# Kernel tuning notes

Measured on AMD Instinct MI355X. Metric: run time of the kernel, lower is better.

Reference implementation:

```python
"""Two-layer hybrid streaming-encoder trunk with parallel gated token mixers.

Each layer applies a sandwich-normalised mixing sub-layer, a sandwich-normalised
SwiGLU sub-layer and a gated per-layer input embedding. The mixing sub-layer
uses one combined input projection whose columns are split among three
chunk-causal mixers and three per-channel merge gates:
  A) gMLP spatial gating unit over 128-position blocks (8 head groups, each with
     a 128x128 position-mixing matrix under a block-causal CHUNK=64 mask),
  B) Conformer convolution module (GLU -> causal depthwise conv width 31 ->
     LayerNorm -> swish -> pointwise projection),
  C) PoolFormer-style multi-scale trailing mean pooling (windows 2/4/8/16 on
     four channel groups, cumulative-sum form, minus identity) with a per-group
     linear map and per-channel scale.
Each branch is projected to D_MODEL, the three are merged by sigmoid gates
computed from the normalised input, and one output projection follows.

Inputs:  x (BATCH, SEQ, D_MODEL) float32, p (DEPTH, BATCH, SEQ, 256) float32,
         per-layer parameters stacked along a leading DEPTH axis.
Output:  (BATCH, SEQ, D_MODEL).
"""
import jax, jax.numpy as jnp
from jax import lax

D_MODEL = 1024
BATCH = 2
SEQ = 8192
DEPTH = 2

CHUNK = 64
PLE_DIM = 256
EPS = 1e-6

D_SGU = 1024
SGU_BLOCK = 128
SGU_HEADS = 8
SGU_HEAD_DIM = D_SGU // SGU_HEADS

D_CONV = 1024
CONV_WIDTH = 31

D_POOL = 1024
POOL_WINDOWS = (2, 4, 8, 16)
POOL_GROUPS = len(POOL_WINDOWS)
POOL_GROUP_DIM = D_POOL // POOL_GROUPS

N_BRANCH = 3
D_IN = 2 * D_SGU + 2 * D_CONV + D_POOL + N_BRANCH * D_MODEL
SPLITS = (2 * D_SGU, 2 * D_SGU + 2 * D_CONV, 2 * D_SGU + 2 * D_CONV + D_POOL)

D_FF = -(-8 * D_MODEL // (3 * 256)) * 256


def rms_norm(x, g):
    xf = x.astype(jnp.float32)
    y = xf * lax.rsqrt(jnp.mean(xf * xf, axis=-1, keepdims=True) + EPS)
    return (y * g.astype(jnp.float32)).astype(x.dtype)


def layer_norm(x, g, b):
    xf = x.astype(jnp.float32)
    mu = jnp.mean(xf, axis=-1, keepdims=True)
    xc = xf - mu
    var = jnp.mean(xc * xc, axis=-1, keepdims=True)
    y = xc * lax.rsqrt(var + EPS) * g.astype(jnp.float32) + b.astype(jnp.float32)
    return y.astype(x.dtype)


def sgu_mask():
    c = jnp.arange(SGU_BLOCK) // CHUNK
    return c[None, :] <= c[:, None]


def spatial_gating(z, w_s, b_s, g_v, b_v):
    u, v = jnp.split(z, 2, axis=-1)
    v = layer_norm(v, g_v, b_v)
    bsz, s, _ = v.shape
    nb = s // SGU_BLOCK
    v = v.reshape(bsz, nb, SGU_BLOCK, SGU_HEADS, SGU_HEAD_DIM)
    w = jnp.where(sgu_mask()[None], w_s, jnp.zeros_like(w_s))
    mixed = jnp.einsum('hij,bnjhc->bnihc', w, v) + b_s.T[None, None, :, :, None]
    return u * mixed.reshape(bsz, s, D_SGU)


def conformer_conv(z, w_dw, b_dw, g_ln, b_ln):
    a, gate = jnp.split(z, 2, axis=-1)
    h = a * jax.nn.sigmoid(gate)
    h = lax.conv_general_dilated(
        h, w_dw, window_strides=(1,), padding=((CONV_WIDTH - 1, 0),),
        dimension_numbers=('NWC', 'WIO', 'NWC'),
        feature_group_count=D_CONV) + b_dw
    h = layer_norm(h, g_ln, b_ln)
    return jax.nn.silu(h)


def multiscale_pool(z, w_pool, s_pool):
    bsz, s, _ = z.shape
    zf = z.astype(jnp.float32)
    cs = jnp.cumsum(zf, axis=1)
    t = jnp.arange(1, s + 1, dtype=jnp.float32)
    outs = []
    for gi, w in enumerate(POOL_WINDOWS):
        sl = slice(gi * POOL_GROUP_DIM, (gi + 1) * POOL_GROUP_DIM)
        c = cs[..., sl]
        prev = jnp.pad(c[:, :s - w], ((0, 0), (w, 0), (0, 0)))
        cnt = jnp.minimum(t, float(w))[None, :, None]
        outs.append((c - prev) / cnt - zf[..., sl])
    pooled = jnp.stack(outs, axis=2).astype(z.dtype)
    mixed = jnp.einsum('bsgc,gcd->bsgd', pooled, w_pool)
    return mixed.reshape(bsz, s, D_POOL) * s_pool


def setup_inputs(seed: int = 0) -> dict:
    key = jax.random.key(seed)
    ks = jax.random.split(key, 32)
    f32 = jnp.float32

    def nrm(k, shape, scale):
        return jax.random.normal(k, shape, f32) * scale

    def gain(k, shape):
        return 1.0 + 0.05 * jax.random.normal(k, shape, f32)

    L = DEPTH
    return {
        "x": nrm(ks[0], (BATCH, SEQ, D_MODEL), 1.0),
        "p": nrm(ks[1], (DEPTH, BATCH, SEQ, PLE_DIM), 1.0),
        "g_mix_pre": gain(ks[2], (L, D_MODEL)),
        "w_in": nrm(ks[3], (L, D_MODEL, D_IN), D_MODEL ** -0.5),
        "w_sgu_s": nrm(ks[4], (L, SGU_HEADS, SGU_BLOCK, SGU_BLOCK), SGU_BLOCK ** -0.5),
        "b_sgu_s": 1.0 + 0.1 * jax.random.normal(ks[5], (L, SGU_HEADS, SGU_BLOCK), f32),
        "g_sgu_v": gain(ks[6], (L, D_SGU)),
        "b_sgu_v": nrm(ks[7], (L, D_SGU), 0.02),
        "w_sgu_out": nrm(ks[8], (L, D_SGU, D_MODEL), D_SGU ** -0.5),
        "w_dw": nrm(ks[9], (L, CONV_WIDTH, 1, D_CONV), CONV_WIDTH ** -0.5),
        "b_dw": nrm(ks[10], (L, D_CONV), 0.02),
        "g_conv_ln": gain(ks[11], (L, D_CONV)),
        "b_conv_ln": nrm(ks[12], (L, D_CONV), 0.02),
        "w_conv_out": nrm(ks[13], (L, D_CONV, D_MODEL), D_CONV ** -0.5),
        "w_pool": nrm(ks[14], (L, POOL_GROUPS, POOL_GROUP_DIM, POOL_GROUP_DIM), POOL_GROUP_DIM ** -0.5),
        "s_pool": 1.0 + 0.1 * jax.random.normal(ks[15], (L, D_POOL), f32),
        "w_pool_out": nrm(ks[16], (L, D_POOL, D_MODEL), D_POOL ** -0.5),
        "w_out": nrm(ks[17], (L, D_MODEL, D_MODEL), D_MODEL ** -0.5),
        "g_mix_post": gain(ks[18], (L, D_MODEL)),
        "g_ffn_pre": gain(ks[19], (L, D_MODEL)),
        "w_ffn_in": nrm(ks[20], (L, D_MODEL, 2 * D_FF), D_MODEL ** -0.5),
        "w_ffn_out": nrm(ks[21], (L, D_FF, D_MODEL), D_FF ** -0.5),
        "g_ffn_post": gain(ks[22], (L, D_MODEL)),
        "w_ple": nrm(ks[23], (L, PLE_DIM, D_MODEL), PLE_DIM ** -0.5),
        "w_ple_gate": nrm(ks[24], (L, D_MODEL, D_MODEL), D_MODEL ** -0.5),
    }


def reference(x, p, g_mix_pre, w_in, w_sgu_s, b_sgu_s, g_sgu_v, b_sgu_v, w_sgu_out,
              w_dw, b_dw, g_conv_ln, b_conv_ln, w_conv_out, w_pool, s_pool, w_pool_out,
              w_out, g_mix_post, g_ffn_pre, w_ffn_in, w_ffn_out, g_ffn_post,
              w_ple, w_ple_gate):
    h = x
    bsz, s, _ = x.shape
    for i in range(DEPTH):
        hn = rms_norm(h, g_mix_pre[i])
        proj = hn @ w_in[i]
        z_sgu, z_conv, z_pool, z_gate = jnp.split(proj, SPLITS, axis=-1)

        br_a = spatial_gating(jax.nn.gelu(z_sgu), w_sgu_s[i], b_sgu_s[i],
                              g_sgu_v[i], b_sgu_v[i]) @ w_sgu_out[i]
        br_b = conformer_conv(z_conv, w_dw[i], b_dw[i],
                              g_conv_ln[i], b_conv_ln[i]) @ w_conv_out[i]
        br_c = multiscale_pool(z_pool, w_pool[i], s_pool[i]) @ w_pool_out[i]

        gates = jax.nn.sigmoid(z_gate).reshape(bsz, s, N_BRANCH, D_MODEL)
        merged = gates[:, :, 0] * br_a + gates[:, :, 1] * br_b + gates[:, :, 2] * br_c
        h = h + rms_norm(merged @ w_out[i], g_mix_post[i])

        hn = rms_norm(h, g_ffn_pre[i])
        f_gate, f_up = jnp.split(hn @ w_ffn_in[i], 2, axis=-1)
        f = (jax.nn.silu(f_gate) * f_up) @ w_ffn_out[i]
        h = h + rms_norm(f, g_ffn_post[i])

        h = h + jax.nn.sigmoid(h @ w_ple_gate[i]) * (p[i] @ w_ple[i])
    return h
```

## Files before the change

kernel.hip:

```cpp
#include <hip/hip_runtime.h>
#include <cstdio>
#include <cstdint>

#ifndef MK_ONE_LAUNCH
#define MK_ONE_LAUNCH 1
#endif

namespace pg8 {
#define PG8_LAS __attribute__((address_space(3)))
typedef unsigned short bf16_t;
typedef short bf16x8 __attribute__((ext_vector_type(8)));
typedef float f32x4 __attribute__((ext_vector_type(4)));
typedef unsigned u32x4 __attribute__((ext_vector_type(4)));
constexpr int BM = 256, BK = 64, HALF = 128, HTB = HALF * BK * 2, STAGE_BYTES = 8 * HTB, NXCD = 8, WGM = 8;

__host__ __device__ __forceinline__ int lds_byte(int r, int c) { const int st = (r >> 4) * 2 + (c >> 5), rr = r & 15, cc = c & 31, ob = rr * 64 + cc * 2; return st * 1024 + (ob ^ (((ob >> 9) & 1) << 5)); }
__host__ __device__ __forceinline__ void stage_rc(int b, int& R, int& C) { const int st = b / 1024, sb = b % 1024, swz = sb ^ (((sb >> 9) & 1) << 5); R = (st >> 1) * 16 + swz / 64; C = (st & 1) * 32 + (swz % 64) / 2; }
__host__ __device__ __forceinline__ int perm32(int rho) { const int n = rho >> 4, i = rho & 15; return 8 * (i >> 2) + 4 * n + (i & 3); }

struct Unit { int pm, pn; };
struct Gemm { const bf16_t* A0; const bf16_t* A1; const bf16_t* A2; const bf16_t* Bt; int lda, ldb, M, N, K, a_pn_off; };

struct StaticOrder {
    int nM, nN, nwg, G, c;
    __host__ __device__ void init(int M, int N, int G_, int c_) { nM = M / BM; nN = N / BM; nwg = nM * nN; G = G_; c = c_; }
    __host__ __device__ bool next(int i, Unit& u) const {
        const long L = (long)i * G + c; if (L >= nwg) return false;
        int wgid = (int)L; { const int q = nwg / NXCD, r = nwg % NXCD, xcd = wgid % NXCD, off = wgid / NXCD; wgid = (xcd < r ? xcd * (q + 1) : r * (q + 1) + (xcd - r) * q) + off; }
        const int nig = WGM * nN, gid = wgid / nig, fm = gid * WGM, gsz = (nM - fm) < WGM ? (nM - fm) : WGM;
        u.pm = fm + ((wgid % nig) % gsz); u.pn = (wgid % nig) / gsz; return true;
    }
};

__device__ __forceinline__ unsigned cvt_pk_bf16(float lo, float hi) { unsigned r; asm volatile("v_cvt_pk_bf16_f32 %0, %1, %2" : "=v"(r) : "v"(lo), "v"(hi)); return r; }
__device__ __forceinline__ u32x4 pack8(const f32x4& a, const f32x4& b) { u32x4 w; w.x = cvt_pk_bf16(a[0], a[1]); w.y = cvt_pk_bf16(a[2], a[3]); w.z = cvt_pk_bf16(b[0], b[1]); w.w = cvt_pk_bf16(b[2], b[3]); return w; }
__device__ __forceinline__ void unpack8(const u32x4& w, f32x4& a, f32x4& b) {
    a[0] = __uint_as_float(w.x << 16); a[1] = __uint_as_float(w.x & 0xffff0000u); a[2] = __uint_as_float(w.y << 16); a[3] = __uint_as_float(w.y & 0xffff0000u);
    b[0] = __uint_as_float(w.z << 16); b[1] = __uint_as_float(w.z & 0xffff0000u); b[2] = __uint_as_float(w.w << 16); b[3] = __uint_as_float(w.w & 0xffff0000u); }
__device__ __forceinline__ float sigmoidf_fast(float x) { return __builtin_amdgcn_rcpf(1.0f + __builtin_amdgcn_exp2f(-1.4426950409f * x)); }
__device__ __forceinline__ float gelu_tanh(float x) { return x * sigmoidf_fast(1.5957691216f * x * (1.0f + 0.044715f * x * x)); }
__device__ __forceinline__ f32x4 sig4(f32x4 v) { f32x4 o; o[0] = sigmoidf_fast(v[0]); o[1] = sigmoidf_fast(v[1]); o[2] = sigmoidf_fast(v[2]); o[3] = sigmoidf_fast(v[3]); return o; }
__device__ __forceinline__ f32x4 gelu4(f32x4 v) { f32x4 o; o[0] = gelu_tanh(v[0]); o[1] = gelu_tanh(v[1]); o[2] = gelu_tanh(v[2]); o[3] = gelu_tanh(v[3]); return o; }

typedef f32x4 Acc[2][2][4][2];

struct EpiG1a {
    static constexpr bool PERM = true, AFTER_DRAIN = false;
    bf16_t *U, *V, *HC, *ZP; const float* rs;
    __device__ __forceinline__ void mid(Acc&, const Unit&, int, int, int, int, int) const {}
    __device__ __forceinline__ void operator()(const Acc& acc, const Unit& u, int wr, int wc, int fr, int fq) const {
        const int row0 = u.pm * BM + wr * 64 + fr, pn = u.pn;
        if (pn < 8) {
            bf16_t* base = (pn < 4 ? U : V) + (pn & 3) * 256 + wc * 32 + 8 * fq;
#pragma unroll
            for (int ai = 0; ai < 2; ++ai)
#pragma unroll
                for (int m = 0; m < 4; ++m) { const int row = row0 + ai * HALF + m * 16; const float r = rs[row]; bf16_t* rowp = base + (size_t)row * 1024;
#pragma unroll
                    for (int bj = 0; bj < 2; ++bj) { const f32x4 v0 = gelu4(acc[ai][bj][m][0] * r), v1 = gelu4(acc[ai][bj][m][1] * r); *(u32x4*)(rowp + bj * HALF) = pack8(v0, v1); } }
        } else if (pn < 16) {
            bf16_t* base = HC + (pn - 8) * 128 + wc * 32 + 8 * fq;
#pragma unroll
            for (int ai = 0; ai < 2; ++ai)
#pragma unroll
                for (int m = 0; m < 4; ++m) { const int row = row0 + ai * HALF + m * 16; const float r = rs[row]; bf16_t* rowp = base + (size_t)row * 1024;
                    const f32x4 v0 = (acc[ai][0][m][0] * r) * sig4(acc[ai][1][m][0] * r), v1 = (acc[ai][0][m][1] * r) * sig4(acc[ai][1][m][1] * r);
                    *(u32x4*)(rowp) = pack8(v0, v1); }
        } else {
            bf16_t* base = ZP + (pn - 16) * 256 + wc * 32 + 8 * fq;
#pragma unroll
            for (int ai = 0; ai < 2; ++ai)
#pragma unroll
                for (int m = 0; m < 4; ++m) { const int row = row0 + ai * HALF + m * 16; const float r = rs[row]; bf16_t* rowp = base + (size_t)row * 1024;
#pragma unroll
                    for (int bj = 0; bj < 2; ++bj) { const f32x4 v0 = acc[ai][bj][m][0] * r, v1 = acc[ai][bj][m][1] * r; *(u32x4*)(rowp + bj * HALF) = pack8(v0, v1); } }
        }
    }
};
struct EpiGate {
    static constexpr bool PERM = true, AFTER_DRAIN = false;
    bf16_t* G; const float* rs; size_t tstride;
    __device__ __forceinline__ void mid(Acc&, const Unit&, int, int, int, int, int) const {}
    __device__ __forceinline__ void operator()(const Acc& acc, const Unit& u, int wr, int wc, int fr, int fq) const {
        const int row0 = u.pm * BM + wr * 64 + fr;
        bf16_t* base = G + (size_t)(u.pn >> 2) * tstride + (u.pn & 3) * 256 + wc * 32 + 8 * fq;
#pragma unroll
        for (int ai = 0; ai < 2; ++ai)
#pragma unroll
            for (int m = 0; m < 4; ++m) { const int row = row0 + ai * HALF + m * 16; const float r = rs[row]; bf16_t* rowp = base + (size_t)row * 1024;
#pragma unroll
                for (int bj = 0; bj < 2; ++bj) { const f32x4 v0 = sig4(acc[ai][bj][m][0] * r), v1 = sig4(acc[ai][bj][m][1] * r); *(u32x4*)(rowp + bj * HALF) = pack8(v0, v1); } }
    }
// ... 177 lines not shown
    }
    PG8_WAIT_V(0);
    if constexpr (!ALIGN_EPI) { if (wr == 0) PG8_BAR; }
    PG8_BAR;
#undef PG8_SA
#undef PG8_SB
#undef PG8_STAGE
#undef PG8_LDA
#undef PG8_LDB
#undef PG8_MMA
#undef PG8_WAIT_V
#undef PG8_WAIT_L
#undef PG8_BAR
#undef PG8_SCHED
}
}

constexpr int NWAVES = 8;
constexpr int BATCH = 2, SEQ = 8192, D = 1024, M = BATCH * SEQ, DEPTH = 2, PLED = 256, DFF = 2816, NIN = 8192;
constexpr float EPS = 1e-6f;
constexpr int N_IN = 25;
enum { I_X = 0, I_P, I_GMIXPRE, I_WIN, I_WSGUS, I_BSGUS, I_GSGUV, I_BSGUV, I_WSGUOUT, I_WDW, I_BDW, I_GCONVLN, I_BCONVLN, I_WCONVOUT, I_WPOOL, I_SPOOL, I_WPOOLOUT,
       I_WOUT, I_GMIXPOST, I_GFFNPRE, I_WFFNIN, I_WFFNOUT, I_GFFNPOST, I_WPLE, I_WPLEGATE };

constexpr size_t MiB = 1u << 20, KiB = 1024;
constexpr size_t WS_CTL = 0, CTL_ZERO_BYTES = 256 * KiB;
constexpr size_t WS_W = 1 * MiB;
constexpr size_t WS_W1A = WS_W, WS_W1B = WS_W + 10 * MiB, WS_WMIX = WS_W + 16 * MiB, WS_WOUT = WS_W + 22 * MiB, WS_WF1 = WS_W + 24 * MiB, WS_WF2 = WS_W + 35 * MiB,
                 WS_WPG = WS_WF2 + (size_t)D * DFF * 2, WS_WPLE = WS_WPG + 2 * MiB, WS_WPL = WS_WPLE + 512 * KiB, WS_WSGU = WS_WPL + 512 * KiB;
static_assert(WS_WSGU + 256 * KiB <= 45 * MiB, "weight region");
constexpr size_t SLOT = 32 * MiB;
constexpr size_t WS_HB0 = 45 * MiB, WS_S0 = WS_HB0 + SLOT, WS_S1 = WS_S0 + SLOT, WS_S2 = WS_S1 + SLOT, WS_S3 = WS_S2 + SLOT, WS_S4 = WS_S3 + SLOT, WS_S5 = WS_S4 + SLOT;
constexpr size_t WS_MISC = WS_S5 + SLOT;
constexpr size_t WS_RS = WS_MISC, WS_RS2 = WS_MISC + 64 * KiB, WS_VST = WS_MISC + 128 * KiB;
constexpr size_t WS_END = WS_MISC + 2 * MiB;
static_assert(WS_END <= 284508160ull, "workspace map exceeds the guaranteed d_ws size");

constexpr int RING_BYTES = 131072;
constexpr int LDSCTL_OFF = RING_BYTES, MISC_OFF = LDSCTL_OFF + 320;
constexpr int LDS_BYTES = 147456;

#define GAS __attribute__((address_space(1)))
#define LAS __attribute__((address_space(3)))
typedef unsigned short bf16;
typedef unsigned v4u __attribute__((ext_vector_type(4)));
typedef unsigned v2u __attribute__((ext_vector_type(2)));
typedef float f32x4 __attribute__((ext_vector_type(4)));
typedef float f32x2 __attribute__((ext_vector_type(2)));
typedef GAS unsigned gu32;
#define RLX_AGENT __ATOMIC_RELAXED, __HIP_MEMORY_SCOPE_AGENT
#define LDS_WAIT() asm volatile("s_waitcnt lgkmcnt(0)" ::: "memory")
#define VM_WAIT() asm volatile("s_waitcnt vmcnt(0)" ::: "memory")
__device__ __forceinline__ unsigned f2bf(float f) { unsigned u = __builtin_bit_cast(unsigned, f); return (u + 0x7fffu + ((u >> 16) & 1u)) >> 16; }
__device__ __forceinline__ unsigned pk2(float lo, float hi) { return f2bf(lo) | (f2bf(hi) << 16); }
__device__ __forceinline__ float bflo(unsigned w) { return __uint_as_float(w << 16); }
__device__ __forceinline__ float bfhi(unsigned w) { return __uint_as_float(w & 0xffff0000u); }

#define XB_TMO      128
#define XB_XCNT(j)  (256  + 64 * (j))
#define XB_XSUB(j)  (1280 + 64 * (j))
#define XB_XGEN(j)  (2304 + 64 * (j))
#define XB_TOP      3328
#define XB_TOPGEN   3392
#define XCD_BAR_WORDS 3456
#define XB_SPIN_CAP (1u << 22)
constexpr int CW_BAR = 4096;
__device__ __forceinline__ unsigned xb_ld(unsigned* p)              { return __hip_atomic_load(p, __ATOMIC_RELAXED, __HIP_MEMORY_SCOPE_AGENT); }
// ... 129 lines not shown
    for (int k = 0; k < 31; ++k) w[k] = *(const f32x2*)(wdw + k * D + c0);
    const f32x2 bd = *(const f32x2*)(F.in[I_BDW] + l * D + c0);
    f32x2 acc[8];
#pragma unroll
    for (int o = 0; o < 8; ++o) acc[o] = bd;
#pragma unroll
    for (int r = 0; r < 38; ++r) {
        f32x2 x = {0.f, 0.f};
        if (tpos0 - 30 + r >= 0) { const unsigned v = *(const unsigned*)(HC + (size_t)(t0 - 30 + r) * D + c0); x.x = bflo(v); x.y = bfhi(v); }
#pragma unroll
        for (int o = 0; o < 8; ++o) { const int k = r - o; if (k >= 0 && k <= 30) acc[o] += w[k] * x; }
    }
    LAS float* red = (LAS float*)F.lds;
    float p[16];
#pragma unroll
    for (int o = 0; o < 8; ++o) { p[2 * o] = wave_sum(acc[o].x + acc[o].y); p[2 * o + 1] = wave_sum(acc[o].x * acc[o].x + acc[o].y * acc[o].y); }
    if (F.lane == 0) {
#pragma unroll
        for (int i = 0; i < 16; ++i) red[F.wave * 16 + i] = p[i]; }
    __syncthreads();
    if (F.tid < 16) { float s = 0.f;
#pragma unroll
        for (int w8 = 0; w8 < 8; ++w8) s += red[w8 * 16 + F.tid];
        red[128 + F.tid] = s; }
    __syncthreads();
    const f32x2 gl = *(const f32x2*)(F.in[I_GCONVLN] + l * D + c0), bl = *(const f32x2*)(F.in[I_BCONVLN] + l * D + c0);
#pragma unroll
    for (int o = 0; o < 8; ++o) { const float mu = red[128 + 2 * o] * (1.f / D); const float var = red[128 + 2 * o + 1] * (1.f / D) - mu * mu; const float rstd = 1.0f / sqrtf(fmaxf(var, 0.f) + EPS);
        float y0 = (acc[o].x - mu) * rstd * gl.x + bl.x, y1 = (acc[o].y - mu) * rstd * gl.y + bl.y;
        y0 = y0 * pg8::sigmoidf_fast(y0); y1 = y1 * pg8::sigmoidf_fast(y1);
        *(unsigned*)(OUT + (size_t)(t0 + o) * D + c0) = pk2(y0, y1); }
    __syncthreads();
}
__device__ __forceinline__ void ph_mix1(Frame& F, int l) {
    const bf16* V = (const bf16*)(F.ws + WS_S1); const bf16* HC = (const bf16*)(F.ws + WS_S2); const bf16* ZP = (const bf16*)(F.ws + WS_S3);
    bf16* ACTB = (bf16*)(F.ws + WS_S4); bf16* PO = (bf16*)(F.ws + WS_S5); f32x2* VST = (f32x2*)(F.ws + WS_VST);
    for (int u = F.vcu; u < M / 8; u += F.G) conv_unit(F, l, u, HC, ACTB);
    const int gw = F.vcu * NWAVES + F.wave, NGW = F.G * NWAVES, lane = F.lane;
    for (int m = gw; m < M; m += NGW) {
        {
            const v4u* vr = (const v4u*)(V + (size_t)m * D) + lane; float x[16]; float s = 0.f;
#pragma unroll
            for (int j = 0; j < 2; ++j) { const v4u w = vr[64 * j];
                x[8 * j + 0] = bflo(w.x); x[8 * j + 1] = bfhi(w.x); x[8 * j + 2] = bflo(w.y); x[8 * j + 3] = bfhi(w.y); x[8 * j + 4] = bflo(w.z); x[8 * j + 5] = bfhi(w.z); x[8 * j + 6] = bflo(w.w); x[8 * j + 7] = bfhi(w.w); }
#pragma unroll
            for (int i = 0; i < 16; ++i) s += x[i];
            const float mu = wave_sum(s) * (1.f / D); float q = 0.f;
#pragma unroll
            for (int i = 0; i < 16; ++i) { const float d = x[i] - mu; q += d * d; }
            const float rstd = 1.0f / sqrtf(wave_sum(q) * (1.f / D) + EPS);
            if (lane == 0) VST[m] = (f32x2){mu, rstd};
        }
        {
            const int w = 2 << (lane >> 4), tpos = m & (SEQ - 1); const int cnt = (tpos + 1) < w ? (tpos + 1) : w;
            float s[16], z0[16];
#pragma unroll
            for (int i = 0; i < 16; ++i) s[i] = 0.f;
            for (int j = 0; j < 16; ++j) {
                if (j < cnt) { const v4u* zr = (const v4u*)(ZP + (size_t)(m - j) * D + 16 * lane); const v4u a = zr[0], b = zr[1];
                    float x[16]; x[0] = bflo(a.x); x[1] = bfhi(a.x); x[2] = bflo(a.y); x[3] = bfhi(a.y); x[4] = bflo(a.z); x[5] = bfhi(a.z); x[6] = bflo(a.w); x[7] = bfhi(a.w);
                    x[8] = bflo(b.x); x[9] = bfhi(b.x); x[10] = bflo(b.y); x[11] = bfhi(b.y); x[12] = bflo(b.z); x[13] = bfhi(b.z); x[14] = bflo(b.w); x[15] = bfhi(b.w);
#pragma unroll
                    for (int i = 0; i < 16; ++i) { s[i] += x[i]; if (j == 0) z0[i] = x[i]; } }
            }
            const float inv = 1.0f / (float)cnt; v4u o0, o1;
            o0.x = pk2(s[0] * inv - z0[0], s[1] * inv - z0[1]); o0.y = pk2(s[2] * inv - z0[2], s[3] * inv - z0[3]); o0.z = pk2(s[4] * inv - z0[4], s[5] * inv - z0[5]); o0.w = pk2(s[6] * inv - z0[6], s[7] * inv - z0[7]);
            o1.x = pk2(s[8] * inv - z0[8], s[9] * inv - z0[9]); o1.y = pk2(s[10] * inv - z0[10], s[11] * inv - z0[11]); o1.z = pk2(s[12] * inv - z0[12], s[13] * inv - z0[13]); o1.w = pk2(s[14] * inv - z0[14], s[15] * inv - z0[15]);
            v4u* po = (v4u*)(PO + (size_t)m * D + 16 * lane); po[0] = o0; po[1] = o1;
        }
    }
}
__device__ __forceinline__ void sgu_unit(Frame& F, int l, int unit) {
    const int nb = unit >> 3, h = unit & 7, t0 = nb * 128, c0 = h * 128, tid = F.tid;
    bf16* U = (bf16*)(F.ws + WS_S0); const bf16* V = (const bf16*)(F.ws + WS_S1); const f32x2* VST = (const f32x2*)(F.ws + WS_VST);
    const float* gv = F.in[I_GSGUV] + l * D + c0; const float* bv = F.in[I_BSGUV] + l * D + c0;
    LAS float* vl = (LAS float*)F.lds;
    for (int e = tid; e < 128 * 16; e += 512) { const int j = e >> 4, c8 = (e & 15) * 8; const v4u w = *(const v4u*)(V + (size_t)(t0 + j) * D + c0 + c8); const f32x2 st = VST[t0 + j];
        float x[8]; x[0] = bflo(w.x); x[1] = bfhi(w.x); x[2] = bflo(w.y); x[3] = bfhi(w.y); x[4] = bflo(w.z); x[5] = bfhi(w.z); x[6] = bflo(w.w); x[7] = bfhi(w.w);
#pragma unroll
        for (int k = 0; k < 8; ++k) vl[j * 132 + c8 + k] = (x[k] - st.x) * st.y * gv[c8 + k] + bv[c8 + k]; }
    __syncthreads();
    const int i = tid >> 2, cq = (tid & 3) * 32; const int jmax = i < 64 ? 64 : 128;
    const float* wrow = F.in[I_WSGUS] + ((size_t)(l * 8 + h) * 128 + i) * 128;
    float acc[32];
#pragma unroll
    for (int k = 0; k < 32; ++k) acc[k] = 0.f;
    for (int j = 0; j < jmax; ++j) { const float w = wrow[j]; const LAS f32x4* vp = (const LAS f32x4*)(vl + j * 132 + cq);
#pragma unroll
        for (int k4 = 0; k4 < 8; ++k4) { const f32x4 x = vp[k4]; acc[4 * k4 + 0] += w * x.x; acc[4 * k4 + 1] += w * x.y; acc[4 * k4 + 2] += w * x.z; acc[4 * k4 + 3] += w * x.w; } }
    const float bias = F.in[I_BSGUS][(l * 8 + h) * 128 + i];
    v4u* up = (v4u*)(U + (size_t)(t0 + i) * D + c0 + cq);
#pragma unroll
    for (int k8 = 0; k8 < 4; ++k8) { const v4u w = up[k8]; v4u o;
        o.x = pk2(bflo(w.x) * (acc[8 * k8 + 0] + bias), bfhi(w.x) * (acc[8 * k8 + 1] + bias)); o.y = pk2(bflo(w.y) * (acc[8 * k8 + 2] + bias), bfhi(w.y) * (acc[8 * k8 + 3] + bias));
        o.z = pk2(bflo(w.z) * (acc[8 * k8 + 4] + bias), bfhi(w.z) * (acc[8 * k8 + 5] + bias)); o.w = pk2(bflo(w.w) * (acc[8 * k8 + 6] + bias), bfhi(w.w) * (acc[8 * k8 + 7] + bias));
        up[k8] = o; }
    __syncthreads();
}
__device__ __forceinline__ void ph_rows_norm(Frame& F, const float* Y, const float* base, const float* gain, bf16* HB, float* rs_out) {
    const int gw = F.vcu * NWAVES + F.wave, NGW = F.G * NWAVES, lane = F.lane;
    for (int m = gw; m < M; m += NGW) {
        const f32x4* yr = (const f32x4*)(Y + (size_t)m * D) + lane; const f32x4* br = (const f32x4*)(base + (size_t)m * D) + lane; const f32x4* gr = (const f32x4*)gain + lane;
        f32x4 y[4]; float s = 0.f;
#pragma unroll
        for (int j = 0; j < 4; ++j) { y[j] = yr[64 * j]; s += (y[j].x * y[j].x + y[j].y * y[j].y) + (y[j].z * y[j].z + y[j].w * y[j].w); }
        const float rstd = 1.0f / sqrtf(wave_sum(s) * (1.f / D) + EPS); float s2 = 0.f;
        f32x4* orow = (f32x4*)(F.out + (size_t)m * D) + lane; unsigned long long* o8 = (unsigned long long*)(HB + (size_t)m * D) + lane;
#pragma unroll
        for (int j = 0; j < 4; ++j) { const f32x4 hn = br[64 * j] + y[j] * rstd * gr[64 * j]; orow[64 * j] = hn; s2 += (hn.x * hn.x + hn.y * hn.y) + (hn.z * hn.z + hn.w * hn.w);
            o8[64 * j] = (unsigned long long)pk2(hn.x, hn.y) | ((unsigned long long)pk2(hn.z, hn.w) << 32); }
        if (rs_out) { s2 = wave_sum(s2); if (lane == 0) rs_out[m] = 1.0f / sqrtf(s2 * (1.f / D) + EPS); }
    }
}

enum { PH_PREP = 0, PH_G1A, PH_MIX1, PH_MIX2, PH_G1B, PH_MERGE, PH_WOUT, PH_ROWS1, PH_FFN1, PH_FFN2, PH_ROWS2, PH_PLEQ, PH_PLE, PH_ROWS3, NPH };
constexpr int N_PHASES = DEPTH * NPH - 1;
struct Args { const float* in[N_IN]; float* out; unsigned char* ws; int ph_lo, ph_hi; };
static_assert(sizeof(Args) == N_IN * 8 + 24, "Args has no padding");

__global__ void __launch_bounds__(NWAVES * 64, 2) mega(Args args) {
    extern __shared__ __attribute__((aligned(16))) unsigned char lds_raw[];
    Frame F;
    F.lds = (LAS unsigned char*)lds_raw;
    F.MISC = (volatile LAS unsigned*)(F.lds + MISC_OFF);
    F.tid = threadIdx.x; F.lane = F.tid & 63; F.wave = __builtin_amdgcn_readfirstlane(F.tid >> 6);
    F.G = gridDim.x; { const int bx = blockIdx.x; F.vcu = (F.G % 8 == 0) ? (bx % 8) * (F.G / 8) + bx / 8 : bx; }
    F.ws = args.ws; F.out = args.out; F.ctl = (gu32*)(args.ws + WS_CTL);
#pragma unroll
    for (int i = 0; i < N_IN; ++i) F.in[i] = args.in[i];
    for (int u = F.tid; u < (LDS_BYTES - LDSCTL_OFF) / 4; u += NWAVES * 64) ((LAS unsigned*)(F.lds + LDSCTL_OFF))[u] = 0u;
    __syncthreads();
    XcdBarrier bar; bar.bar = (unsigned*)(F.ctl + CW_BAR); bar.x = 0; bar.st = nullptr;
    const bool multi = (args.ph_hi - args.ph_lo) > 1;
    if (multi) bar = xcd_barrier_post((unsigned*)(F.ctl + CW_BAR), F.MISC + 8);

    unsigned char* ws = F.ws;
    const size_t TS = (size_t)M * D;

    for (int ph = args.ph_lo; ph < args.ph_hi; ++ph) {
        { int t_ = threadIdx.x; asm volatile("" : "+v"(t_)); F.tid = t_; F.lane = t_ & 63; F.wave = __builtin_amdgcn_readfirstlane(t_ >> 6);
          unsigned long long w_ = (unsigned long long)args.ws; asm volatile("" : "+s"(w_)); ws = (unsigned char*)(GAS unsigned char*)w_; F.ws = ws; }
        bf16* HB0 = (bf16*)(ws + WS_HB0); bf16* S0 = (bf16*)(ws + WS_S0); bf16* S1 = (bf16*)(ws + WS_S1); bf16* S2 = (bf16*)(ws + WS_S2); bf16* S3 = (bf16*)(ws + WS_S3);
        bf16* S4 = (bf16*)(ws + WS_S4); bf16* S5 = (bf16*)(ws + WS_S5);
        float* RS = (float*)(ws + WS_RS); float* RS2 = (float*)(ws + WS_RS2);
        const int l = ph / NPH, k = ph % NPH;
        if (k == PH_PREP) ph_prep(F, l);
        if (k == PH_G1A) {
            pg8::Gemm g{HB0, nullptr, nullptr, (const bf16*)(ws + WS_W1A), D, D, M, 5120, D, 0}; pg8::StaticOrder S; S.init(M, 5120, F.G, (int)blockIdx.x);
            pg8::EpiG1a E{S0, S1, S2, S3, RS};
            pg8::gemm_phase<pg8::EpiG1a, true, false>(F.lds, g, S, E, F.tid);
        }
        if (k == PH_MIX1) ph_mix1(F, l);
        if (k == PH_MIX2) { for (int u = F.vcu; u < 1024; u += F.G) sgu_unit(F, l, u); }
        if (k == PH_MIX2 || k == PH_PLEQ) {
            pg8::Gemm g; pg8::EpiBf16 E;
            if (k == PH_MIX2) { g = pg8::Gemm{S5, nullptr, nullptr, (const bf16*)(ws + WS_WPL), D, 256, M, D, 256, 256}; E = pg8::EpiBf16{S5, D}; }
            else { g = pg8::Gemm{S0, nullptr, nullptr, (const bf16*)(ws + WS_WPLE), PLED, PLED, M, D, PLED, 0}; E = pg8::EpiBf16{S1, D}; }
            pg8::StaticOrder S; S.init(M, D, F.G, (int)blockIdx.x);
            pg8::gemm_phase<pg8::EpiBf16, false, false>(F.lds, g, S, E, F.tid);
        }
        if (k == PH_G1B) {
            pg8::Gemm g{HB0, nullptr, nullptr, (const bf16*)(ws + WS_W1B), D, D, M, 3072, D, 0}; pg8::StaticOrder S; S.init(M, 3072, F.G, (int)blockIdx.x);
            pg8::EpiGate E{S1, RS, TS};
            pg8::gemm_phase<pg8::EpiGate, true, false>(F.lds, g, S, E, F.tid);
        }
        if (k == PH_MERGE) {
            pg8::Gemm g{S0, S4, S5, (const bf16*)(ws + WS_WMIX), D, 3 * D, M, D, 3 * D, 0}; pg8::StaticOrder S; S.init(M, D, F.G, (int)blockIdx.x);
            pg8::EpiMerged E{HB0, S1, TS};
            pg8::gemm_phase<pg8::EpiMerged, false, true>(F.lds, g, S, E, F.tid);
        }
        if (k == PH_WOUT || k == PH_FFN2) {
            pg8::Gemm g; pg8::EpiF32 E;
            if (k == PH_WOUT) { g = pg8::Gemm{HB0, nullptr, nullptr, (const bf16*)(ws + WS_WOUT), D, D, M, D, D, 0}; E = pg8::EpiF32{(float*)S1, D}; }
            else { g = pg8::Gemm{S1, nullptr, nullptr, (const bf16*)(ws + WS_WF2), DFF, DFF, M, D, DFF, 0}; E = pg8::EpiF32{(float*)S4, D}; }
            pg8::StaticOrder S; S.init(M, D, F.G, (int)blockIdx.x);
            pg8::gemm_phase<pg8::EpiF32, false, false>(F.lds, g, S, E, F.tid);
        }
        if (k == PH_ROWS1) ph_rows_norm(F, (const float*)S1, l == 0 ? F.in[I_X] : F.out, F.in[I_GMIXPOST] + l * D, S0, RS2);
        if (k == PH_FFN1) {
            pg8::Gemm g{S0, nullptr, nullptr, (const bf16*)(ws + WS_WF1), D, D, M, 2 * DFF, D, 0}; pg8::StaticOrder S; S.init(M, 2 * DFF, F.G, (int)blockIdx.x);
            pg8::EpiSwiGLU E{S1, DFF, RS2};
            pg8::gemm_phase<pg8::EpiSwiGLU, true, false>(F.lds, g, S, E, F.tid);
        }
        if (k == PH_ROWS2) {
            ph_rows_norm(F, (const float*)S4, F.out, F.in[I_GFFNPOST] + l * D, HB0, nullptr);
            const f32x4* pp = (const f32x4*)(F.in[I_P] + (size_t)l * M * PLED); v2u* po = (v2u*)S0;
            for (int e = F.vcu * 512 + F.tid; e < M * PLED / 4; e += F.G * 512) { const f32x4 v = pp[e]; v2u o; o.x = pk2(v.x, v.y); o.y = pk2(v.z, v.w); po[e] = o; }
        }
        if (k == PH_PLE) {
            pg8::Gemm g{HB0, nullptr, nullptr, (const bf16*)(ws + WS_WPG), D, D, M, D, D, 0}; pg8::StaticOrder S; S.init(M, D, F.G, (int)blockIdx.x);
            pg8::EpiPle E{F.out, S1};
            pg8::gemm_phase<pg8::EpiPle, false, false>(F.lds, g, S, E, F.tid);
        }
        if (k == PH_ROWS3) { const int gw = F.vcu * NWAVES + F.wave, NGW = F.G * NWAVES;
            for (int m = gw; m < M; m += NGW) row_to_bf16_rs(F.out + (size_t)m * D, HB0 + (size_t)m * D, RS + m, F.lane); }
        if (ph + 1 < args.ph_hi) xcd_barrier(bar);
    }
}

extern "C" void kernel_launch(void* const* d_in, const int* in_sizes, int n_in, void* d_out, int out_size, void* d_ws, size_t ws_size, hipStream_t stream) {
    static int grid = 0;
    if (grid == 0) {
        if (n_in != N_IN || in_sizes[0] != M * D || out_size != M * D || ws_size < WS_END) { fprintf(stderr, "kernel_launch: unexpected shapes (n_in %d, in0 %d, out %d, ws %zu < %zu)\n", n_in, n_in > 0 ? in_sizes[0] : -1, out_size, ws_size, (size_t)WS_END); grid = -1; return; }
        int dev = 0, cus = 0, per_cu = 0;
        if (hipGetDevice(&dev) != hipSuccess || hipDeviceGetAttribute(&cus, hipDeviceAttributeMultiprocessorCount, dev) != hipSuccess) { grid = -1; return; }
        if (hipFuncSetAttribute((const void*)mega, hipFuncAttributeMaxDynamicSharedMemorySize, LDS_BYTES) != hipSuccess) { fprintf(stderr, "kernel_launch: hipFuncSetAttribute failed\n"); grid = -1; return; }
        if (hipOccupancyMaxActiveBlocksPerMultiprocessor(&per_cu, (const void*)mega, NWAVES * 64, LDS_BYTES) != hipSuccess || per_cu < 1) { fprintf(stderr, "kernel_launch: occupancy query says %d blocks per CU\n", per_cu); }
        (void)hipGetLastError();
        grid = cus;
    }
    if (grid < 0) return;
    if (hipMemsetAsync((char*)d_ws + WS_CTL, 0, CTL_ZERO_BYTES, stream) != hipSuccess) return;
    Args a{};
    for (int i = 0; i < N_IN; ++i) a.in[i] = (const float*)d_in[i];
    a.out = (float*)d_out; a.ws = (unsigned char*)d_ws;
#if MK_ONE_LAUNCH
    a.ph_lo = 0; a.ph_hi = N_PHASES;
    hipLaunchKernelGGL(mega, dim3(grid), dim3(NWAVES * 64), LDS_BYTES, stream, a);
#else
    for (int ph = 0; ph < N_PHASES; ++ph) { a.ph_lo = ph; a.ph_hi = ph + 1; hipLaunchKernelGGL(mega, dim3(grid), dim3(NWAVES * 64), LDS_BYTES, stream, a); }
#endif
}
```

Baseline: 2.591 ms.

## Merge mixer phases, fuse SGU stats into G1a epilogue, MFMA SGU, regroup PLE GEMMs

Fuses the LayerNorm statistics of the SGU V half into the G1a GEMM epilogue as per-tile partial sums, which removes the separate per-row stats pass. The SGU position-mixing matmul moves from scalar FP32 FMA to bf16 MFMA using transposed LDS reads. The pooling is rewritten as chunked sliding windows held in registers. The mix phases are merged into one, and the small pool-projection and PLE GEMMs are folded into the G1B and FFN1 phases, which removes two grid barriers per layer. The costs are bf16 precision in the SGU matmul, E[x^2]-mu^2 variance, and a workspace buffer relayout.

```diff
diff --git a/kernel.hip b/kernel.hip
--- a/kernel.hip
+++ b/kernel.hip
@@ -46,7 +46,7 @@
 
 struct EpiG1a {
     static constexpr bool PERM = true, AFTER_DRAIN = false;
-    bf16_t *U, *V, *HC, *ZP; const float* rs;
+    bf16_t *U, *V, *HC, *ZP; const float* rs; float* vstp;
     __device__ __forceinline__ void mid(Acc&, const Unit&, int, int, int, int, int) const {}
     __device__ __forceinline__ void operator()(const Acc& acc, const Unit& u, int wr, int wc, int fr, int fq) const {
         const int row0 = u.pm * BM + wr * 64 + fr, pn = u.pn;
@@ -56,8 +56,13 @@
             for (int ai = 0; ai < 2; ++ai)
 #pragma unroll
                 for (int m = 0; m < 4; ++m) { const int row = row0 + ai * HALF + m * 16; const float r = rs[row]; bf16_t* rowp = base + (size_t)row * 1024;
-#pragma unroll
-                    for (int bj = 0; bj < 2; ++bj) { const f32x4 v0 = gelu4(acc[ai][bj][m][0] * r), v1 = gelu4(acc[ai][bj][m][1] * r); *(u32x4*)(rowp + bj * HALF) = pack8(v0, v1); } }
+                    float s1 = 0.f, s2 = 0.f;
+#pragma unroll
+                    for (int bj = 0; bj < 2; ++bj) { const f32x4 v0 = gelu4(acc[ai][bj][m][0] * r), v1 = gelu4(acc[ai][bj][m][1] * r); *(u32x4*)(rowp + bj * HALF) = pack8(v0, v1);
+                        s1 += ((v0[0] + v0[1]) + (v0[2] + v0[3])) + ((v1[0] + v1[1]) + (v1[2] + v1[3]));
+                        s2 += ((v0[0] * v0[0] + v0[1] * v0[1]) + (v0[2] * v0[2] + v0[3] * v0[3])) + ((v1[0] * v1[0] + v1[1] * v1[1]) + (v1[2] * v1[2] + v1[3] * v1[3])); }
+                    if (pn >= 4) { s1 += __shfl_xor(s1, 16); s1 += __shfl_xor(s1, 32); s2 += __shfl_xor(s2, 16); s2 += __shfl_xor(s2, 32);
+                        if (fq == 0) { float* q = vstp + ((size_t)row * 16 + (pn - 4) * 4 + wc) * 2; q[0] = s1; q[1] = s2; } } }
         } else if (pn < 16) {
             bf16_t* base = HC + (pn - 8) * 128 + wc * 32 + 8 * fq;
 #pragma unroll
@@ -301,7 +306,8 @@
 constexpr size_t SLOT = 32 * MiB;
 constexpr size_t WS_HB0 = 45 * MiB, WS_S0 = WS_HB0 + SLOT, WS_S1 = WS_S0 + SLOT, WS_S2 = WS_S1 + SLOT, WS_S3 = WS_S2 + SLOT, WS_S4 = WS_S3 + SLOT, WS_S5 = WS_S4 + SLOT;
 constexpr size_t WS_MISC = WS_S5 + SLOT;
-constexpr size_t WS_RS = WS_MISC, WS_RS2 = WS_MISC + 64 * KiB, WS_VST = WS_MISC + 128 * KiB;
+constexpr size_t WS_VSTP = WS_MISC;
+constexpr size_t WS_RS = 256 * KiB, WS_RS2 = 320 * KiB;
 constexpr size_t WS_END = WS_MISC + 2 * MiB;
 static_assert(WS_END <= 284508160ull, "workspace map exceeds the guaranteed d_ws size");
 
@@ -497,70 +503,69 @@
         *(unsigned*)(OUT + (size_t)(t0 + o) * D + c0) = pk2(y0, y1); }
     __syncthreads();
 }
-__device__ __forceinline__ void ph_mix1(Frame& F, int l) {
-    const bf16* V = (const bf16*)(F.ws + WS_S1); const bf16* HC = (const bf16*)(F.ws + WS_S2); const bf16* ZP = (const bf16*)(F.ws + WS_S3);
-    bf16* ACTB = (bf16*)(F.ws + WS_S4); bf16* PO = (bf16*)(F.ws + WS_S5); f32x2* VST = (f32x2*)(F.ws + WS_VST);
+template <int W>
+__device__ __forceinline__ void pool_item(const bf16* ZP, bf16* PO, int chunk, int g, int lane) {
+    const int t0 = chunk * 16, tpos0 = t0 & (SEQ - 1), col = g * 256 + 4 * lane;
+    constexpr int NR = 16 + W - 1;
+    v2u x[NR];
+#pragma unroll
+    for (int r = 0; r < NR; ++r) { if (tpos0 - (W - 1) + r >= 0) x[r] = *(const v2u*)(ZP + (size_t)(t0 - (W - 1) + r) * D + col); else x[r] = (v2u){0u, 0u}; }
+#pragma unroll
+    for (int o = 0; o < 16; ++o) { float s0 = 0.f, s1 = 0.f, s2 = 0.f, s3 = 0.f;
+#pragma unroll
+        for (int j = 0; j < W; ++j) { const v2u v = x[o + W - 1 - j]; s0 += bflo(v.x); s1 += bfhi(v.x); s2 += bflo(v.y); s3 += bfhi(v.y); }
+        const int cnt = (tpos0 + o + 1) < W ? (tpos0 + o + 1) : W; const float inv = 1.0f / (float)cnt; const v2u z = x[o + W - 1];
+        v2u ov; ov.x = pk2(s0 * inv - bflo(z.x), s1 * inv - bfhi(z.x)); ov.y = pk2(s2 * inv - bflo(z.y), s3 * inv - bfhi(z.y));
+        *(v2u*)(PO + (size_t)(t0 + o) * D + col) = ov; }
+}
+typedef short v4i16_t __attribute__((ext_vector_type(4)));
+typedef short bf16x8v __attribute__((ext_vector_type(8)));
+__device__ __forceinline__ void sgu_unit(Frame& F, int l, int unit, bf16* U, const bf16* V, const float* VSTP) {
+    const int nb = unit >> 3, h = unit & 7, t0 = nb * 128, c0 = h * 128, tid = F.tid, lane = F.lane, w = F.wave;
+    LAS f32x2* ST = (LAS f32x2*)F.lds; LAS unsigned char* VL = F.lds + 1024; LAS unsigned char* WM = F.lds + 1024 + 34816;
+    if (tid < 128) { const f32x4* pp = (const f32x4*)(VSTP + (size_t)(t0 + tid) * 32); float s1 = 0.f, s2 = 0.f;
+#pragma unroll
+        for (int k = 0; k < 8; ++k) { const f32x4 v = pp[k]; s1 += v.x + v.z; s2 += v.y + v.w; }
+        const float mu = s1 * (1.f / D), var = s2 * (1.f / D) - mu * mu; ST[tid] = (f32x2){mu, 1.0f / sqrtf(fmaxf(var, 0.f) + EPS)}; }
+    { const bf16* wsrc = (const bf16*)(F.ws + WS_WSGU) + (size_t)h * 128 * 128;
+      for (int e = tid; e < 2048; e += 512) { const int i = e >> 4, ch = e & 15; const v4u q = *(const v4u*)(wsrc + i * 128 + ch * 8); *(LAS v4u*)(WM + i * 272 + ch * 16) = q; } }
+    __syncthreads();
+    { const float* gv = F.in[I_GSGUV] + l * D + c0; const float* bv = F.in[I_BSGUV] + l * D + c0;
+      for (int e = tid; e < 2048; e += 512) { const int j = e >> 4, c8 = (e & 15) * 8; const v4u q = *(const v4u*)(V + (size_t)(t0 + j) * D + c0 + c8); const f32x2 st = ST[j];
+          const f32x4 g0 = *(const f32x4*)(gv + c8), g1 = *(const f32x4*)(gv + c8 + 4), b0 = *(const f32x4*)(bv + c8), b1 = *(const f32x4*)(bv + c8 + 4);
+          v4u o; o.x = pk2((bflo(q.x) - st.x) * st.y * g0.x + b0.x, (bfhi(q.x) - st.x) * st.y * g0.y + b0.y); o.y = pk2((bflo(q.y) - st.x) * st.y * g0.z + b0.z, (bfhi(q.y) - st.x) * st.y * g0.w + b0.w);
+          o.z = pk2((bflo(q.z) - st.x) * st.y * g1.x + b1.x, (bfhi(q.z) - st.x) * st.y * g1.y + b1.y); o.w = pk2((bflo(q.w) - st.x) * st.y * g1.z + b1.z, (bfhi(q.w) - st.x) * st.y * g1.w + b1.w);
+          *(LAS v4u*)(VL + j * 272 + c8 * 2) = o; } }
+    __syncthreads();
+    const int fr = lane & 15, fq = lane >> 4, q4 = (lane & 15) >> 2, p4 = lane & 3;
+    f32x4 acc[8];
+#pragma unroll
+    for (int c = 0; c < 8; ++c) acc[c] = (f32x4){0.f, 0.f, 0.f, 0.f};
+#pragma unroll
+    for (int ks = 0; ks < 4; ++ks) {
+        const bf16x8v bfr = *(const LAS bf16x8v*)(WM + (16 * w + fr) * 272 + (32 * ks + 8 * fq) * 2);
+#pragma unroll
+        for (int c = 0; c < 8; ++c) {
+            const v4i16_t lo = __builtin_amdgcn_ds_read_tr16_b64_v4i16((LAS v4i16_t*)(VL + (32 * ks + 8 * fq + q4) * 272 + (16 * c + 4 * p4) * 2));
+            const v4i16_t hi = __builtin_amdgcn_ds_read_tr16_b64_v4i16((LAS v4i16_t*)(VL + (32 * ks + 8 * fq + 4 + q4) * 272 + (16 * c + 4 * p4) * 2));
+            const bf16x8v afr = __builtin_shufflevector(lo, hi, 0, 1, 2, 3, 4, 5, 6, 7);
+            acc[c] = __builtin_amdgcn_mfma_f32_16x16x32_bf16(afr, bfr, acc[c], 0, 0, 0);
+        }
+    }
+    { const int i = 16 * w + fr; const float bias = F.in[I_BSGUS][(l * 8 + h) * 128 + i];
+#pragma unroll
+      for (int c = 0; c < 8; ++c) { v2u* up = (v2u*)(U + (size_t)(t0 + i) * D + c0 + 16 * c + 4 * fq); const v2u uu = *up; v2u o;
+          o.x = pk2(bflo(uu.x) * (acc[c][0] + bias), bfhi(uu.x) * (acc[c][1] + bias)); o.y = pk2(bflo(uu.y) * (acc[c][2] + bias), bfhi(uu.y) * (acc[c][3] + bias)); *up = o; } }
+    __syncthreads();
+}
+__device__ __forceinline__ void ph_mix(Frame& F, int l) {
+    bf16* U = (bf16*)(F.ws + WS_S0); const bf16* V = (const bf16*)(F.ws + WS_S1); const bf16* HC = (const bf16*)(F.ws + WS_S2); const bf16* ZP = (const bf16*)(F.ws + WS_S3);
+    bf16* ACTB = (bf16*)(F.ws + WS_S4); bf16* PO = (bf16*)(F.ws + WS_S5); const float* VSTP = (const float*)(F.ws + WS_VSTP);
     for (int u = F.vcu; u < M / 8; u += F.G) conv_unit(F, l, u, HC, ACTB);
-    const int gw = F.vcu * NWAVES + F.wave, NGW = F.G * NWAVES, lane = F.lane;
-    for (int m = gw; m < M; m += NGW) {
-        {
-            const v4u* vr = (const v4u*)(V + (size_t)m * D) + lane; float x[16]; float s = 0.f;
-#pragma unroll
-            for (int j = 0; j < 2; ++j) { const v4u w = vr[64 * j];
-                x[8 * j + 0] = bflo(w.x); x[8 * j + 1] = bfhi(w.x); x[8 * j + 2] = bflo(w.y); x[8 * j + 3] = bfhi(w.y); x[8 * j + 4] = bflo(w.z); x[8 * j + 5] = bfhi(w.z); x[8 * j + 6] = bflo(w.w); x[8 * j + 7] = bfhi(w.w); }
-#pragma unroll
-            for (int i = 0; i < 16; ++i) s += x[i];
-            const float mu = wave_sum(s) * (1.f / D); float q = 0.f;
-#pragma unroll
-            for (int i = 0; i < 16; ++i) { const float d = x[i] - mu; q += d * d; }
-            const float rstd = 1.0f / sqrtf(wave_sum(q) * (1.f / D) + EPS);
-            if (lane == 0) VST[m] = (f32x2){mu, rstd};
-        }
-        {
-            const int w = 2 << (lane >> 4), tpos = m & (SEQ - 1); const int cnt = (tpos + 1) < w ? (tpos + 1) : w;
-            float s[16], z0[16];
-#pragma unroll
-            for (int i = 0; i < 16; ++i) s[i] = 0.f;
-            for (int j = 0; j < 16; ++j) {
-                if (j < cnt) { const v4u* zr = (const v4u*)(ZP + (size_t)(m - j) * D + 16 * lane); const v4u a = zr[0], b = zr[1];
-                    float x[16]; x[0] = bflo(a.x); x[1] = bfhi(a.x); x[2] = bflo(a.y); x[3] = bfhi(a.y); x[4] = bflo(a.z); x[5] = bfhi(a.z); x[6] = bflo(a.w); x[7] = bfhi(a.w);
-                    x[8] = bflo(b.x); x[9] = bfhi(b.x); x[10] = bflo(b.y); x[11] = bfhi(b.y); x[12] = bflo(b.z); x[13] = bfhi(b.z); x[14] = bflo(b.w); x[15] = bfhi(b.w);
-#pragma unroll
-                    for (int i = 0; i < 16; ++i) { s[i] += x[i]; if (j == 0) z0[i] = x[i]; } }
-            }
-            const float inv = 1.0f / (float)cnt; v4u o0, o1;
-            o0.x = pk2(s[0] * inv - z0[0], s[1] * inv - z0[1]); o0.y = pk2(s[2] * inv - z0[2], s[3] * inv - z0[3]); o0.z = pk2(s[4] * inv - z0[4], s[5] * inv - z0[5]); o0.w = pk2(s[6] * inv - z0[6], s[7] * inv - z0[7]);
-            o1.x = pk2(s[8] * inv - z0[8], s[9] * inv - z0[9]); o1.y = pk2(s[10] * inv - z0[10], s[11] * inv - z0[11]); o1.z = pk2(s[12] * inv - z0[12], s[13] * inv - z0[13]); o1.w = pk2(s[14] * inv - z0[14], s[15] * inv - z0[15]);
-            v4u* po = (v4u*)(PO + (size_t)m * D + 16 * lane); po[0] = o0; po[1] = o1;
-        }
-    }
-}
-__device__ __forceinline__ void sgu_unit(Frame& F, int l, int unit) {
-    const int nb = unit >> 3, h = unit & 7, t0 = nb * 128, c0 = h * 128, tid = F.tid;
-    bf16* U = (bf16*)(F.ws + WS_S0); const bf16* V = (const bf16*)(F.ws + WS_S1); const f32x2* VST = (const f32x2*)(F.ws + WS_VST);
-    const float* gv = F.in[I_GSGUV] + l * D + c0; const float* bv = F.in[I_BSGUV] + l * D + c0;
-    LAS float* vl = (LAS float*)F.lds;
-    for (int e = tid; e < 128 * 16; e += 512) { const int j = e >> 4, c8 = (e & 15) * 8; const v4u w = *(const v4u*)(V + (size_t)(t0 + j) * D + c0 + c8); const f32x2 st = VST[t0 + j];
-        float x[8]; x[0] = bflo(w.x); x[1] = bfhi(w.x); x[2] = bflo(w.y); x[3] = bfhi(w.y); x[4] = bflo(w.z); x[5] = bfhi(w.z); x[6] = bflo(w.w); x[7] = bfhi(w.w);
-#pragma unroll
-        for (int k = 0; k < 8; ++k) vl[j * 132 + c8 + k] = (x[k] - st.x) * st.y * gv[c8 + k] + bv[c8 + k]; }
-    __syncthreads();
-    const int i = tid >> 2, cq = (tid & 3) * 32; const int jmax = i < 64 ? 64 : 128;
-    const float* wrow = F.in[I_WSGUS] + ((size_t)(l * 8 + h) * 128 + i) * 128;
-    float acc[32];
-#pragma unroll
-    for (int k = 0; k < 32; ++k) acc[k] = 0.f;
-    for (int j = 0; j < jmax; ++j) { const float w = wrow[j]; const LAS f32x4* vp = (const LAS f32x4*)(vl + j * 132 + cq);
-#pragma unroll
-        for (int k4 = 0; k4 < 8; ++k4) { const f32x4 x = vp[k4]; acc[4 * k4 + 0] += w * x.x; acc[4 * k4 + 1] += w * x.y; acc[4 * k4 + 2] += w * x.z; acc[4 * k4 + 3] += w * x.w; } }
-    const float bias = F.in[I_BSGUS][(l * 8 + h) * 128 + i];
-    v4u* up = (v4u*)(U + (size_t)(t0 + i) * D + c0 + cq);
-#pragma unroll
-    for (int k8 = 0; k8 < 4; ++k8) { const v4u w = up[k8]; v4u o;
-        o.x = pk2(bflo(w.x) * (acc[8 * k8 + 0] + bias), bfhi(w.x) * (acc[8 * k8 + 1] + bias)); o.y = pk2(bflo(w.y) * (acc[8 * k8 + 2] + bias), bfhi(w.y) * (acc[8 * k8 + 3] + bias));
-        o.z = pk2(bflo(w.z) * (acc[8 * k8 + 4] + bias), bfhi(w.z) * (acc[8 * k8 + 5] + bias)); o.w = pk2(bflo(w.w) * (acc[8 * k8 + 6] + bias), bfhi(w.w) * (acc[8 * k8 + 7] + bias));
-        up[k8] = o; }
-    __syncthreads();
+    for (int u = F.vcu; u < 1024; u += F.G) sgu_unit(F, l, u, U, V, VSTP);
+    const int gw = F.vcu * NWAVES + F.wave, NGW = F.G * NWAVES;
+    for (int it = gw; it < 4096; it += NGW) { const int chunk = it >> 2, g = it & 3;
+        if (g == 0) pool_item<2>(ZP, PO, chunk, 0, F.lane); else if (g == 1) pool_item<4>(ZP, PO, chunk, 1, F.lane); else if (g == 2) pool_item<8>(ZP, PO, chunk, 2, F.lane); else pool_item<16>(ZP, PO, chunk, 3, F.lane); }
 }
 __device__ __forceinline__ void ph_rows_norm(Frame& F, const float* Y, const float* base, const float* gain, bf16* HB, float* rs_out) {
     const int gw = F.vcu * NWAVES + F.wave, NGW = F.G * NWAVES, lane = F.lane;
@@ -578,7 +583,7 @@
     }
 }
 
-enum { PH_PREP = 0, PH_G1A, PH_MIX1, PH_MIX2, PH_G1B, PH_MERGE, PH_WOUT, PH_ROWS1, PH_FFN1, PH_FFN2, PH_ROWS2, PH_PLEQ, PH_PLE, PH_ROWS3, NPH };
+enum { PH_PREP = 0, PH_G1A, PH_MIX, PH_G1B, PH_MERGE, PH_WOUT, PH_ROWS1, PH_FFN1, PH_FFN2, PH_ROWS2, PH_PLE, PH_ROWS3, NPH };
 constexpr int N_PHASES = DEPTH * NPH - 1;
 struct Args { const float* in[N_IN]; float* out; unsigned char* ws; int ph_lo, ph_hi; };
 static_assert(sizeof(Args) == N_IN * 8 + 24, "Args has no padding");
@@ -612,18 +617,10 @@
         if (k == PH_PREP) ph_prep(F, l);
         if (k == PH_G1A) {
             pg8::Gemm g{HB0, nullptr, nullptr, (const bf16*)(ws + WS_W1A), D, D, M, 5120, D, 0}; pg8::StaticOrder S; S.init(M, 5120, F.G, (int)blockIdx.x);
-            pg8::EpiG1a E{S0, S1, S2, S3, RS};
+            pg8::EpiG1a E{S0, S1, S2, S3, RS, (float*)(ws + WS_VSTP)};
             pg8::gemm_phase<pg8::EpiG1a, true, false>(F.lds, g, S, E, F.tid);
         }
-        if (k == PH_MIX1) ph_mix1(F, l);
-        if (k == PH_MIX2) { for (int u = F.vcu; u < 1024; u += F.G) sgu_unit(F, l, u); }
-        if (k == PH_MIX2 || k == PH_PLEQ) {
-            pg8::Gemm g; pg8::EpiBf16 E;
-            if (k == PH_MIX2) { g = pg8::Gemm{S5, nullptr, nullptr, (const bf16*)(ws + WS_WPL), D, 256, M, D, 256, 256}; E = pg8::EpiBf16{S5, D}; }
-            else { g = pg8::Gemm{S0, nullptr, nullptr, (const bf16*)(ws + WS_WPLE), PLED, PLED, M, D, PLED, 0}; E = pg8::EpiBf16{S1, D}; }
-            pg8::StaticOrder S; S.init(M, D, F.G, (int)blockIdx.x);
-            pg8::gemm_phase<pg8::EpiBf16, false, false>(F.lds, g, S, E, F.tid);
-        }
+        if (k == PH_MIX) ph_mix(F, l);
         if (k == PH_G1B) {
             pg8::Gemm g{HB0, nullptr, nullptr, (const bf16*)(ws + WS_W1B), D, D, M, 3072, D, 0}; pg8::StaticOrder S; S.init(M, 3072, F.G, (int)blockIdx.x);
             pg8::EpiGate E{S1, RS, TS};
@@ -640,6 +637,9 @@
             else { g = pg8::Gemm{S1, nullptr, nullptr, (const bf16*)(ws + WS_WF2), DFF, DFF, M, D, DFF, 0}; E = pg8::EpiF32{(float*)S4, D}; }
             pg8::StaticOrder S; S.init(M, D, F.G, (int)blockIdx.x);
             pg8::gemm_phase<pg8::EpiF32, false, false>(F.lds, g, S, E, F.tid);
+            if (k == PH_WOUT) {
+                const f32x4* pp = (const f32x4*)(F.in[I_P] + (size_t)l * M * PLED); v2u* po = (v2u*)S4;
+                for (int e = F.vcu * 512 + F.tid; e < M * PLED / 4; e += F.G * 512) { const f32x4 v = pp[e]; v2u o; o.x = pk2(v.x, v.y); o.y = pk2(v.z, v.w); po[e] = o; } }
         }
         if (k == PH_ROWS1) ph_rows_norm(F, (const float*)S1, l == 0 ? F.in[I_X] : F.out, F.in[I_GMIXPOST] + l * D, S0, RS2);
         if (k == PH_FFN1) {
@@ -647,14 +647,17 @@
             pg8::EpiSwiGLU E{S1, DFF, RS2};
             pg8::gemm_phase<pg8::EpiSwiGLU, true, false>(F.lds, g, S, E, F.tid);
         }
-        if (k == PH_ROWS2) {
-            ph_rows_norm(F, (const float*)S4, F.out, F.in[I_GFFNPOST] + l * D, HB0, nullptr);
-            const f32x4* pp = (const f32x4*)(F.in[I_P] + (size_t)l * M * PLED); v2u* po = (v2u*)S0;
-            for (int e = F.vcu * 512 + F.tid; e < M * PLED / 4; e += F.G * 512) { const f32x4 v = pp[e]; v2u o; o.x = pk2(v.x, v.y); o.y = pk2(v.z, v.w); po[e] = o; }
-        }
+        if (k == PH_G1B || k == PH_FFN1) {
+            pg8::Gemm g; pg8::EpiBf16 E; pg8::StaticOrder S;
+            if (k == PH_G1B) { g = pg8::Gemm{S5, nullptr, nullptr, (const bf16*)(ws + WS_WPL), D, 256, M, D, 256, 256}; E = pg8::EpiBf16{S5, D}; S.init(M, D, F.G, (int)blockIdx.x); }
+            else { g = pg8::Gemm{S4, nullptr, nullptr, (const bf16*)(ws + WS_WPLE), PLED, PLED, M, D, PLED, 0}; E = pg8::EpiBf16{HB0, D};
+                   if (F.G == 256) S.init(M, D, 128, (int)blockIdx.x >= 128 ? (int)blockIdx.x - 128 : (1 << 24)); else S.init(M, D, F.G, (int)blockIdx.x); }
+            pg8::gemm_phase<pg8::EpiBf16, false, false>(F.lds, g, S, E, F.tid);
+        }
+        if (k == PH_ROWS2) ph_rows_norm(F, (const float*)S4, F.out, F.in[I_GFFNPOST] + l * D, S0, nullptr);
         if (k == PH_PLE) {
-            pg8::Gemm g{HB0, nullptr, nullptr, (const bf16*)(ws + WS_WPG), D, D, M, D, D, 0}; pg8::StaticOrder S; S.init(M, D, F.G, (int)blockIdx.x);
-            pg8::EpiPle E{F.out, S1};
+            pg8::Gemm g{S0, nullptr, nullptr, (const bf16*)(ws + WS_WPG), D, D, M, D, D, 0}; pg8::StaticOrder S; S.init(M, D, F.G, (int)blockIdx.x);
+            pg8::EpiPle E{F.out, HB0};
             pg8::gemm_phase<pg8::EpiPle, false, false>(F.lds, g, S, E, F.tid);
         }
         if (k == PH_ROWS3) { const int gw = F.vcu * NWAVES + F.wave, NGW = F.G * NWAVES;
```

Measured after the change: 2.244 ms. -13.4%, faster.
